# Kernel optimization log

Measured on AMD Instinct MI355X. Metric: run time of the kernel, lower is better.

## Reference

```python
import math
import jax, jax.numpy as jnp
from jax import lax
import numpy as np

D_MODEL = 1024
BATCH = 16
SEQ = 256
DEPTH = 2
DEC_BATCH = 4
DEC_SEQ = 2048
PAST_LEN = 256

GRID_W = 64
HEAD_DIM = 64
N_HEADS_A = 8
N_KV_A = 2
REP_A = N_HEADS_A // N_KV_A
N_HEADS_C = 4
SSM_WIDTH = 256
SSM_GROUP = 16
SSM_GROUPS = SSM_WIDTH // SSM_GROUP
SSM_STATE = 64
NA_WIN_R = 8
NA_WIN_C = 16
Q_BLOCK = 128
D_FF = -(-8 * D_MODEL // (3 * 256)) * 256
ROPE_THETA = 10000.0
ROT_HALF = HEAD_DIM // 2
ROT_FREQS = ROT_HALF // 2
WIDTH_A = N_HEADS_A * HEAD_DIM
KV_WIDTH_A = N_KV_A * HEAD_DIM
WIDTH_C = N_HEADS_C * HEAD_DIM
N_BRANCH = 3
IN_WIDTH = WIDTH_A + 2 * KV_WIDTH_A + SSM_WIDTH + 3 * WIDTH_C + N_BRANCH * D_MODEL
EPS = 1e-6


F32 = jnp.float32


def rms_norm(x, g):
    x32 = x.astype(F32)
    y = x32 * lax.rsqrt(jnp.mean(x32 * x32, axis=-1, keepdims=True) + EPS) * g.astype(F32)
    return y.astype(x.dtype)


def adaln(cvec, lp):
    m = jax.nn.silu(cvec) @ lp["w_mod"] + lp["b_mod"]
    return jnp.split(m, 6, axis=-1)


def modulate(h, shift, scale):
    return h * (1 + scale[:, None, :]) + shift[:, None, :]


def axial_rope_tables(L):
    t = jnp.arange(L)
    row = (t // GRID_W).astype(F32)
    col = (t % GRID_W).astype(F32)
    inv = 1.0 / (ROPE_THETA ** (jnp.arange(ROT_FREQS, dtype=F32) / ROT_FREQS))
    ar = row[:, None] * inv[None]
    ac = col[:, None] * inv[None]
    return jnp.cos(ar), jnp.sin(ar), jnp.cos(ac), jnp.sin(ac)


def _rot(xs, cos, sin):
    x1, x2 = xs[..., :ROT_FREQS], xs[..., ROT_FREQS:]
    return jnp.concatenate([x1 * cos - x2 * sin, x2 * cos + x1 * sin], axis=-1)


def apply_axial_rope(x, tables):
    cr, sr, cc, sc = tables
    shp = (x.shape[1],) + (1,) * (x.ndim - 3) + (ROT_FREQS,)
    cr, sr, cc, sc = (a.reshape(shp) for a in (cr, sr, cc, sc))
    x32 = x.astype(F32)
    out = jnp.concatenate([_rot(x32[..., :ROT_HALF], cr, sr), _rot(x32[..., ROT_HALF:], cc, sc)], axis=-1)
    return out.astype(x.dtype)


def blocked_attention(q, k, v):
    bsz, lq, g, r, hd = q.shape
    nb = lq // Q_BLOCK
    qb = jnp.moveaxis(q.reshape(bsz, nb, Q_BLOCK, g, r, hd), 1, 0)
    scale = HEAD_DIM ** -0.5

    def block(qi):
        s = jnp.einsum('bqgrd,bkgd->bgrqk', qi, k).astype(F32) * scale
        p = jax.nn.softmax(s, axis=-1).astype(v.dtype)
        return jnp.einsum('bgrqk,bkgd->bqgrd', p, v)

    o = lax.map(block, qb)
    return jnp.moveaxis(o, 0, 1).reshape(bsz, lq, g, r, hd)


def neighborhood_attention(q, k, v, ck, cv, bias_table):
    bsz, L, H, hd = q.shape
    rows = L // GRID_W
    wr = min(NA_WIN_R, rows)
    wc = NA_WIN_C
    nw = wr * wc
    t = jnp.arange(L)
    r = t // GRID_W
    col = t % GRID_W
    rs = jnp.clip(r - wr // 2, 0, rows - wr)
    cs = jnp.clip(col - wc // 2, 0, GRID_W - wc)
    kr = rs[:, None] + jnp.arange(wr)[None]
    kc = cs[:, None] + jnp.arange(wc)[None]
    idx = (kr[:, :, None] * GRID_W + kc[:, None, :]).reshape(L, nw)
    dr = kr - r[:, None] + (NA_WIN_R - 1)
    dc = kc - col[:, None] + (NA_WIN_C - 1)
    bias = bias_table[:, dr[:, :, None], dc[:, None, :]].reshape(H, L, nw)
    nb = L // Q_BLOCK
    qb = jnp.moveaxis(q.reshape(bsz, nb, Q_BLOCK, H, hd), 1, 0)
    ib = idx.reshape(nb, Q_BLOCK, nw)
    bb = jnp.moveaxis(bias.reshape(H, nb, Q_BLOCK, nw), 1, 0)
    scale = HEAD_DIM ** -0.5

    def block(args):
        qi, ii, bi = args
        kg = jnp.take(k, ii, axis=1)
        vg = jnp.take(v, ii, axis=1)
        s_loc = jnp.einsum('bqhd,bqwhd->bhqw', qi, kg).astype(F32) * scale + bi[None].astype(F32)
        s_ctx = jnp.einsum('bqhd,bkhd->bhqk', qi, ck).astype(F32) * scale
        p = jax.nn.softmax(jnp.concatenate([s_loc, s_ctx], axis=-1), axis=-1).astype(v.dtype)
        return (jnp.einsum('bhqw,bqwhd->bqhd', p[..., :nw], vg)
                + jnp.einsum('bhqk,bkhd->bqhd', p[..., nw:], cv))

    o = lax.map(block, (qb, ib, bb))
    return jnp.moveaxis(o, 0, 1).reshape(bsz, L, H, hd)


def _scan_combine(e1, e2):
    a1, b1 = e1
    a2, b2 = e2
    return a1 * a2, a2 * b1 + b2


def ssm_scan(u32, lam_re, lam_im, log_step, b_re, b_im, c_re, c_im, h0, reverse):
    step = jnp.exp(log_step.astype(F32))
    lam = lax.complex(lam_re.astype(F32), lam_im.astype(F32))
    lam_bar = jnp.exp(lam * step[:, None])
    b = lax.complex(b_re.astype(F32), b_im.astype(F32))
    b_bar = ((lam_bar - 1) / lam)[..., None] * b
    cmat = lax.complex(c_re.astype(F32), c_im.astype(F32))
    bu = jnp.einsum('blgc,gpc->blgp', u32.astype(jnp.complex64), b_bar)
    if reverse:
        bu = jnp.flip(bu, axis=1)
    bu = bu.at[:, 0].add(lam_bar[None] * h0)
    a = jnp.broadcast_to(lam_bar, bu.shape)
    _, h = lax.associative_scan(_scan_combine, (a, bu), axis=1)
    h_final = h[:, -1]
    if reverse:
        h = jnp.flip(h, axis=1)
    y = jnp.real(jnp.einsum('blgp,gcp->blgc', h, cmat))
    return y, h_final


def s5_mixer(u, lp, state):
    bsz, L, _ = u.shape
    u32 = u.astype(F32).reshape(bsz, L, SSM_GROUPS, SSM_GROUP)
    st = state.astype(F32)
    ys, finals = [], []
    for d in range(2):
        h0 = lax.complex(st[:, d, 0], st[:, d, 1])
        y, hf = ssm_scan(u32, lp["ssm_lam_re"][d], lp["ssm_lam_im"][d], lp["ssm_log_step"][d],
                         lp["ssm_b_re"][d], lp["ssm_b_im"][d], lp["ssm_c_re"][d], lp["ssm_c_im"][d],
                         h0, reverse=(d == 1))
        ys.append(y)
        finals.append(jnp.stack([jnp.real(hf), jnp.imag(hf)], axis=1))
    y = (ys[0] + ys[1]).reshape(bsz, L, SSM_WIDTH) + lp["ssm_d"].astype(F32) * u32.reshape(bsz, L, SSM_WIDTH)
    y = jax.nn.gelu(y)
    y = y * jax.nn.sigmoid(y @ lp["ssm_w_glu"].astype(F32))
    return y.astype(u.dtype), jnp.stack(finals, axis=1)


def project_inputs(h, lp):
    bsz, L, _ = h.shape
    p = h @ lp["w_in"]
    sizes = [WIDTH_A, KV_WIDTH_A, KV_WIDTH_A, SSM_WIDTH, WIDTH_C, WIDTH_C, WIDTH_C]
    offs = [int(o) for o in np.cumsum(sizes)]
    qa, ka, va, u, qc, kc, vc, g = jnp.split(p, offs, axis=-1)
    qa = rms_norm(qa.reshape(bsz, L, N_KV_A, REP_A, HEAD_DIM), lp["qn_g"])
    ka = rms_norm(ka.reshape(bsz, L, N_KV_A, HEAD_DIM), lp["kn_g"])
    va = va.reshape(bsz, L, N_KV_A, HEAD_DIM)
    qc = qc.reshape(bsz, L, N_HEADS_C, HEAD_DIM)
    kc = kc.reshape(bsz, L, N_HEADS_C, HEAD_DIM)
    vc = vc.reshape(bsz, L, N_HEADS_C, HEAD_DIM)
    g = g.reshape(bsz, L, N_BRANCH, D_MODEL)
    return qa, ka, va, u, qc, kc, vc, g


def merge_branches(oa, ob, oc, g, lp):
    bsz, L = oa.shape[:2]
    gs = jax.nn.sigmoid(g)
    merged = (gs[:, :, 0] * (oa.reshape(bsz, L, WIDTH_A) @ lp["w_br_a"])
              + gs[:, :, 1] * (ob @ lp["w_br_b"])
              + gs[:, :, 2] * (oc.reshape(bsz, L, WIDTH_C) @ lp["w_br_c"]))
    return merged @ lp["w_out"]


def swiglu(h, lp):
    gu = h @ lp["w_ffn_gu"]
    gt, up = jnp.split(gu, 2, axis=-1)
    return (jax.nn.silu(gt) * up) @ lp["w_ffn_d"]


def trunk_layer(x, cvec, lp, mix_fn):
    sh1, sc1, gt1, sh2, sc2, gt2 = adaln(cvec, lp)
    h = modulate(rms_norm(x, lp["norm1_g"]), sh1, sc1)
    qa, ka, va, u, qc, kc, vc, g = project_inputs(h, lp)
    oa, ob, oc, aux = mix_fn(qa, ka, va, u, qc, kc, vc)
    x = x + gt1[:, None, :] * merge_branches(oa, ob, oc, g, lp)
    h2 = modulate(rms_norm(x, lp["norm2_g"]), sh2, sc2)
    x = x + gt2[:, None, :] * swiglu(h2, lp)
    return x, aux


def setup_inputs(seed: int = 0) -> dict:
    key = jax.random.key(seed)
    ks = iter(jax.random.split(key, 48))
    nrm = lambda shape, s=1.0: jax.random.normal(next(ks), shape, F32) * s
    D = D_MODEL
    n_idx = jnp.arange(SSM_STATE, dtype=F32)
    inp = {}
    inp["x_prompt"] = nrm((BATCH, SEQ, D))
    inp["x_sample"] = nrm((DEC_BATCH, DEC_SEQ, D))
    inp["c"] = nrm((DEC_BATCH, D))
    inp["cache_ga_k"] = nrm((DEC_BATCH, DEPTH, PAST_LEN, N_KV_A, HEAD_DIM))
    inp["cache_ga_v"] = nrm((DEC_BATCH, DEPTH, PAST_LEN, N_KV_A, HEAD_DIM))
    inp["cache_na_k"] = nrm((DEC_BATCH, DEPTH, PAST_LEN, N_HEADS_C, HEAD_DIM))
    inp["cache_na_v"] = nrm((DEC_BATCH, DEPTH, PAST_LEN, N_HEADS_C, HEAD_DIM))
    inp["state_ssm"] = nrm((DEC_BATCH, DEPTH, 2, 2, SSM_GROUPS, SSM_STATE), 0.1)
    inp["c_ctx"] = nrm((D,))
    inp["w_mod"] = nrm((DEPTH, D, 6 * D), 0.5 * D ** -0.5)
    inp["b_mod"] = nrm((DEPTH, 6 * D), 0.02)
    inp["norm1_g"] = 1.0 + nrm((DEPTH, D), 0.01)
    inp["w_in"] = nrm((DEPTH, D, IN_WIDTH), D ** -0.5)
    inp["qn_g"] = 1.0 + nrm((DEPTH, HEAD_DIM), 0.01)
    inp["kn_g"] = 1.0 + nrm((DEPTH, HEAD_DIM), 0.01)
    inp["ssm_lam_re"] = -0.5 + nrm((DEPTH, 2, SSM_GROUPS, SSM_STATE), 0.01)
    inp["ssm_lam_im"] = math.pi * n_idx + nrm((DEPTH, 2, SSM_GROUPS, SSM_STATE), 0.01)
    inp["ssm_log_step"] = jax.random.uniform(next(ks), (DEPTH, 2, SSM_GROUPS), F32,
                                             minval=math.log(1e-3), maxval=math.log(1e-1))
    inp["ssm_b_re"] = nrm((DEPTH, 2, SSM_GROUPS, SSM_STATE, SSM_GROUP), (2 * SSM_GROUP) ** -0.5)
    inp["ssm_b_im"] = nrm((DEPTH, 2, SSM_GROUPS, SSM_STATE, SSM_GROUP), (2 * SSM_GROUP) ** -0.5)
    inp["ssm_c_re"] = nrm((DEPTH, 2, SSM_GROUPS, SSM_GROUP, SSM_STATE), SSM_STATE ** -0.5)
    inp["ssm_c_im"] = nrm((DEPTH, 2, SSM_GROUPS, SSM_GROUP, SSM_STATE), SSM_STATE ** -0.5)
    inp["ssm_d"] = nrm((DEPTH, SSM_WIDTH))
    inp["ssm_w_glu"] = nrm((DEPTH, SSM_WIDTH, SSM_WIDTH), SSM_WIDTH ** -0.5)
    inp["na_bias"] = nrm((DEPTH, N_HEADS_C, 2 * NA_WIN_R - 1, 2 * NA_WIN_C - 1), 0.02)
    inp["w_br_a"] = nrm((DEPTH, WIDTH_A, D), WIDTH_A ** -0.5)
    inp["w_br_b"] = nrm((DEPTH, SSM_WIDTH, D), SSM_WIDTH ** -0.5)
    inp["w_br_c"] = nrm((DEPTH, WIDTH_C, D), WIDTH_C ** -0.5)
    inp["w_out"] = nrm((DEPTH, D, D), D ** -0.5)
    inp["norm2_g"] = 1.0 + nrm((DEPTH, D), 0.01)
    inp["w_ffn_gu"] = nrm((DEPTH, D, 2 * D_FF), D ** -0.5)
    inp["w_ffn_d"] = nrm((DEPTH, D_FF, D), D_FF ** -0.5)
    inp["final_g"] = 1.0 + nrm((D,), 0.01)
    return inp
# ... rest of the reference not shown
```

## Files before the change

kernel.hip:

```cpp
#include <hip/hip_runtime.h>
#include <hip/hip_cooperative_groups.h>
#include <hip/hip_bf16.h>
#include <cstdio>
#include <cstdint>
namespace cg = cooperative_groups;

#ifndef MK_MULTI
#define MK_MULTI 0
#endif

namespace pg8 {
#define PG8_LAS __attribute__((address_space(3)))
typedef unsigned short bf16_t;
typedef short bf16x8 __attribute__((ext_vector_type(8)));
typedef float f32x4 __attribute__((ext_vector_type(4)));
typedef unsigned u32x4 __attribute__((ext_vector_type(4)));
constexpr int BM = 256, BK = 64, HALF = 128, HTB = HALF * BK * 2  , STAGE_BYTES = 8 * HTB, NXCD = 8, WGM = 8;

__host__ __device__ __forceinline__ int lds_byte(int r, int c) { const int st = (r >> 4) * 2 + (c >> 5), rr = r & 15, cc = c & 31, ob = rr * 64 + cc * 2; return st * 1024 + (ob ^ (((ob >> 9) & 1) << 5)); }
__host__ __device__ __forceinline__ void stage_rc(int b, int& R, int& C) { const int st = b / 1024, sb = b % 1024, swz = sb ^ (((sb >> 9) & 1) << 5); R = (st >> 1) * 16 + swz / 64; C = (st & 1) * 32 + (swz % 64) / 2; }
__host__ __device__ __forceinline__ int perm32(int rho) { const int n = rho >> 4, i = rho & 15; return 8 * (i >> 2) + 4 * n + (i & 3); }

struct Unit { int pm, pn; };
struct Gemm { const bf16_t* A; const bf16_t* Bt; int M, N, K; };
// ... 421 lines not shown
                asm volatile("" ::: "memory");
            }
    }
};

struct EpiGlu {
    static constexpr bool PERM = false, AFTER_DRAIN = false;
    bf16* OB;
    __device__ __forceinline__ void operator()(const f32x4 (&acc)[2][2][4][2], const Unit& u, int wr, int wc, int fr_, int fq_) const {
        const int ln_ = FRESH_LANE(), fr = ln_ & 15, fq = ln_ >> 4;
#pragma unroll
        for (int ai = 0; ai < 2; ++ai)
#pragma unroll
            for (int m = 0; m < 4; ++m) {
                const int row = u.pm * 256 + ai * 128 + wr * 64 + m * 16 + fr;
                bf16* p = OB + (size_t)row * 256 + wc * 32 + 4 * fq;
#pragma unroll
                for (int bj = 0; bj < 2; ++bj)
#pragma unroll
                    for (int n = 0; n < 2; ++n) { bf16* q = p + bj * 128 + n * 16; const u32x2 yv = *(const u32x2*)q; const f32x4 a = acc[ai][bj][m][n];
                        const float y0 = bf2f(yv.x & 0xffffu), y1 = bf2f(yv.x >> 16), y2 = bf2f(yv.y & 0xffffu), y3 = bf2f(yv.y >> 16);
                        u32x2 w; w.x = cvtpk(y0 * sigmoidf_(a[0]), y1 * sigmoidf_(a[1])); w.y = cvtpk(y2 * sigmoidf_(a[2]), y3 * sigmoidf_(a[3])); *(u32x2*)q = w; }
                asm volatile("" ::: "memory");
            }
    }
};

template <int MODE> struct EpiBr {
    static constexpr bool PERM = false, AFTER_DRAIN = false;
    const bf16* G; bf16* MF; bf16* MG;
    __device__ __forceinline__ void operator()(const f32x4 (&acc)[2][2][4][2], const Unit& u, int wr, int wc, int fr_, int fq_) const {
        const int ln_ = FRESH_LANE(), fr = ln_ & 15, fq = ln_ >> 4;
        const int col0 = u.pn * 256 + wc * 32 + 4 * fq;
#pragma unroll
        for (int ai = 0; ai < 2; ++ai)
#pragma unroll
            for (int m = 0; m < 4; ++m) {
                const int row = u.pm * 256 + ai * 128 + wr * 64 + m * 16 + fr;
#pragma unroll
                for (int bj = 0; bj < 2; ++bj)
#pragma unroll
                    for (int n = 0; n < 2; ++n) { const int c = col0 + bj * 128 + n * 16; const u32x2 gv = *(const u32x2*)(G + (size_t)row * 3072 + c); const f32x4 a = acc[ai][bj][m][n];
                        f32x4 r = {bf2f(gv.x & 0xffffu) * a[0], bf2f(gv.x >> 16) * a[1], bf2f(gv.y & 0xffffu) * a[2], bf2f(gv.y >> 16) * a[3]};
                        bf16* mp = MF + (size_t)row * 1024 + c;
                        if (MODE >= 1) { const u32x2 mv = *(const u32x2*)mp; r[0] += bf2f(mv.x & 0xffffu); r[1] += bf2f(mv.x >> 16); r[2] += bf2f(mv.y & 0xffffu); r[3] += bf2f(mv.y >> 16); }
                        u32x2 w; w.x = cvtpk(r[0], r[1]); w.y = cvtpk(r[2], r[3]);
                        *(u32x2*)((MODE <= 1 ? mp : MG + (size_t)row * 1024 + c)) = w; }
                asm volatile("" ::: "memory");
            }
    }
};

namespace att {
constexpr int SLOTB = 8192, LDS_K = 0, LDS_V = 16384, LDS_WS = 32768, LDS_OST = 34816, LDS_BIAS = 67584;
constexpr float THR = 8.0f;
#define SBAR() __builtin_amdgcn_sched_barrier(0)
__device__ __forceinline__ void glds16(const void* gsrc, unsigned lds_dst) { unsigned keep;
    asm volatile("s_mov_b32 %0, m0\n\ts_mov_b32 m0, %2\n\ts_nop 0\n\tglobal_load_lds_dwordx4 %1, off\n\ts_mov_b32 m0, %0" : "=&s"(keep) : "v"(gsrc), "s"(lds_dst) : "memory"); }
#define WAIT_BAR0() asm volatile("s_waitcnt vmcnt(0) lgkmcnt(0)\n\ts_barrier" ::: "memory")
typedef LAS const char* lds_cptr;
__device__ __forceinline__ void qkt(f32x16& p0, f32x16& p1, lds_cptr kb, const bf16x8* qr, const f32x16& negm) {
#pragma unroll
    for (int d0 = 0; d0 < 4; ++d0) {
        const bf16x8 b0 = *(const LAS bf16x8*)(kb + d0 * 2048);
        const bf16x8 b1 = *(const LAS bf16x8*)(kb + d0 * 2048 + 512);
        if (d0 == 0) { p0 = __builtin_amdgcn_mfma_f32_32x32x16_bf16(b0, qr[0], negm, 0, 0, 0); p1 = __builtin_amdgcn_mfma_f32_32x32x16_bf16(b1, qr[0], negm, 0, 0, 0); }
        else { p0 = __builtin_amdgcn_mfma_f32_32x32x16_bf16(b0, qr[d0], p0, 0, 0, 0); p1 = __builtin_amdgcn_mfma_f32_32x32x16_bf16(b1, qr[d0], p1, 0, 0, 0); }
    }
}
__device__ __forceinline__ float rowmax(const f32x16& p0, const f32x16& p1) {
    float a = fmaxf(fmaxf(p0[0], p0[1]), p1[0]), b = fmaxf(fmaxf(p0[2], p0[3]), p1[1]); a = fmaxf(fmaxf(a, p1[2]), p1[3]);
#pragma unroll
    for (int r = 4; r < 16; r += 4) { a = fmaxf(fmaxf(a, p0[r]), p0[r + 1]); b = fmaxf(fmaxf(b, p0[r + 2]), p0[r + 3]); a = fmaxf(fmaxf(a, p1[r]), p1[r + 1]); b = fmaxf(fmaxf(b, p1[r + 2]), p1[r + 3]); }
    const float m = fmaxf(a, b);
    auto rr = __builtin_amdgcn_permlane32_swap(__float_as_uint(m), __float_as_uint(m), false, false);
    return fmaxf(__uint_as_float(rr[0]), __uint_as_float(rr[1]));
}
__device__ __forceinline__ void pv(f32x16* o, int vb, bf16x8 pa0, bf16x8 pa1, bf16x8 pa2, bf16x8 pa3) {
#pragma unroll
    for (int d0 = 0; d0 < 2; ++d0) { s16x4 lo[4], hi[4];
#pragma unroll
        for (int ks = 0; ks < 4; ++ks) {
            asm volatile("ds_read_b64_tr_b16 %0,%1 offset:%c2" : "=&v"(lo[ks]) : "v"(vb), "i"(d0 * 4096 + ks * 1024) : "memory");
            asm volatile("ds_read_b64_tr_b16 %0,%1 offset:%c2" : "=&v"(hi[ks]) : "v"(vb), "i"(d0 * 4096 + ks * 1024 + 512) : "memory"); }
        asm volatile("s_waitcnt lgkmcnt(0)" ::: "memory"); SBAR();
#define PK(k) (bf16x8){lo[k][0], lo[k][1], lo[k][2], lo[k][3], hi[k][0], hi[k][1], hi[k][2], hi[k][3]}
        o[d0] = __builtin_amdgcn_mfma_f32_32x32x16_bf16(pa0, PK(0), o[d0], 0, 0, 0);
        o[d0] = __builtin_amdgcn_mfma_f32_32x32x16_bf16(pa1, PK(1), o[d0], 0, 0, 0);
        o[d0] = __builtin_amdgcn_mfma_f32_32x32x16_bf16(pa2, PK(2), o[d0], 0, 0, 0);
        o[d0] = __builtin_amdgcn_mfma_f32_32x32x16_bf16(pa3, PK(3), o[d0], 0, 0, 0);
#undef PK
    }
}
template <bool NA>
__device__ __forceinline__ void attn_unit(const bf16* Qw, const bf16* Kc, const bf16* Vc, const bf16* Kl, const bf16* Vl, int NT,
                                          bf16* Ow, int opitch, char* shm, int qrow, int rlo, const float* biasg, const int wid) {
    const int lane = FRESH_LANE(), tid = wid * 64 + lane, r32 = lane & 31, hi = lane >> 5;
    const unsigned lds0 = (unsigned)(uintptr_t)shm;
    const lds_cptr shm3 = (lds_cptr)shm;
    LAS float* wsf = (LAS float*)(shm3 + LDS_WS) + wid * 64;
    LAS float* bias_s = (LAS float*)(shm3 + LDS_BIAS);
    if (NA) { if (tid < 465) bias_s[tid] = biasg[tid] * LOG2E; }
    const int koff = lane * 64 + wid * 8;
    const int voff = (16 * (wid & 3) + (lane >> 2)) * 64 + (wid >> 2) * 32 + (lane & 3) * 8;
    const unsigned kdst = lds0 + LDS_K + wid * 1024, vdst = lds0 + LDS_V + wid * 1024;
#define ATT_DMA(t, slot) do { const bf16* kt_ = (t) < 4 ? Kc + (t) * 4096 : Kl + ((t) - 4) * 4096; const bf16* vt_ = (t) < 4 ? Vc + (t) * 4096 : Vl + ((t) - 4) * 4096; \
        glds16(kt_ + koff, (unsigned)__builtin_amdgcn_readfirstlane(kdst + (slot))); glds16(vt_ + voff, (unsigned)__builtin_amdgcn_readfirstlane(vdst + (slot))); } while (0)
    ATT_DMA(0, 0);
    bf16x8 qr[4];
#pragma unroll
    for (int d0 = 0; d0 < 4; ++d0) qr[d0] = *(const bf16x8*)(Qw + (size_t)r32 * 64 + d0 * 16 + hi * 8);
    float mhat = 0.f, l_reg = 0.f; f32x16 o[2]; o[0] = f32x16{}; o[1] = f32x16{}; f32x16 negm = f32x16{};
    const lds_cptr kp0 = shm3 + LDS_K + hi * 1024 + r32 * 16;
    const int vb0 = (int)(lds0 + LDS_V) + ((lane >> 4) & 1) * 32 + (lane & 3) * 8 + (4 * hi + ((lane & 15) >> 2)) * 64;
    const int qc = (wid & 1) * 32 + r32, cs = clampi(qc - 8, 0, 48), rs = clampi(qrow - 4, 0, 24);
    for (int t = 0; t < NT; ++t) {
        WAIT_BAR0();
        const int slot = (t & 1) * SLOTB;
        if (t + 1 < NT) ATT_DMA(t + 1, SLOTB - slot);
        f32x16 p0, p1;
        qkt(p0, p1, kp0 + slot, qr, negm);
        if (NA && t >= 4) {
            const int kr = rlo + t - 4;
            if (kr < rs || kr >= rs + 8) {
#pragma unroll
                for (int r = 0; r < 16; ++r) { p0[r] = -INFINITY; p1[r] = -INFINITY; }
            } else {
                const LAS float* brow = bias_s + (kr - qrow + 7) * 31;
#pragma unroll
                for (int r = 0; r < 16; ++r) {
                    const int kc = crow(r, hi);
                    const int i0 = clampi(kc - qc + 15, 0, 30), i1 = clampi(kc + 32 - qc + 15, 0, 30);
                    const float b0 = brow[i0], b1 = brow[i1];
                    p0[r] = ((unsigned)(kc - cs) < 16u) ? p0[r] + b0 : -INFINITY;
                    p1[r] = ((unsigned)(kc + 32 - cs) < 16u) ? p1[r] + b1 : -INFINITY;
                }
            }
        }
        const float rm = rowmax(p0, p1);
        if (t == 0 || __any(rm > THR)) {
            const float dl = (t == 0) ? rm : fmaxf(rm, 0.f);
            mhat += dl;
#pragma unroll
            for (int r = 0; r < 16; ++r) { p0[r] -= dl; p1[r] -= dl; negm[r] = -mhat; }
            if (t > 0) {
                const float f = __builtin_amdgcn_exp2f(-dl); l_reg *= f;
                if (hi == 0) wsf[r32] = f;
                asm volatile("s_waitcnt lgkmcnt(0)" ::: "memory");
#pragma unroll
                for (int r = 0; r < 16; ++r) { const float fr_ = wsf[crow(r, hi)]; o[0][r] *= fr_; o[1][r] *= fr_; }
                asm volatile("s_waitcnt lgkmcnt(0)" ::: "memory");
            }
        }
        float sacc = 0.f;
#pragma unroll
        for (int r = 0; r < 16; ++r) { p0[r] = __builtin_amdgcn_exp2f(p0[r]); p1[r] = __builtin_amdgcn_exp2f(p1[r]); sacc += p0[r] + p1[r]; }
        l_reg += sacc;
        u32x4 pw0, pw1, pw2, pw3;
        pw0 = (u32x4){cvtpk(p0[0], p0[1]), cvtpk(p0[2], p0[3]), cvtpk(p0[4], p0[5]), cvtpk(p0[6], p0[7])};
        pw1 = (u32x4){cvtpk(p0[8], p0[9]), cvtpk(p0[10], p0[11]), cvtpk(p0[12], p0[13]), cvtpk(p0[14], p0[15])};
        pw2 = (u32x4){cvtpk(p1[0], p1[1]), cvtpk(p1[2], p1[3]), cvtpk(p1[4], p1[5]), cvtpk(p1[6], p1[7])};
        pw3 = (u32x4){cvtpk(p1[8], p1[9]), cvtpk(p1[10], p1[11]), cvtpk(p1[12], p1[13]), cvtpk(p1[14], p1[15])};
        SBAR();
        pv(o, vb0 + slot, __builtin_bit_cast(bf16x8, pw0), __builtin_bit_cast(bf16x8, pw1), __builtin_bit_cast(bf16x8, pw2), __builtin_bit_cast(bf16x8, pw3));
    }
    { auto rr = __builtin_amdgcn_permlane32_swap(__float_as_uint(l_reg), __float_as_uint(l_reg), false, false); l_reg = __uint_as_float(rr[0]) + __uint_as_float(rr[1]); }
    if (hi == 0) wsf[32 + r32] = l_reg; asm volatile("s_waitcnt lgkmcnt(0)" ::: "memory");
    float rli[16];
#pragma unroll
    for (int r = 0; r < 16; ++r) rli[r] = __builtin_amdgcn_rcpf(wsf[32 + crow(r, hi)]);
    { LAS bf16* stg = (LAS bf16*)(shm3 + LDS_OST) + wid * 2048;
#pragma unroll
      for (int r = 0; r < 16; ++r) { const int orow = crow(r, hi);
#pragma unroll
          for (int d0 = 0; d0 < 2; ++d0) stg[orow * 64 + d0 * 32 + r32] = (bf16)(cvtpk(o[d0][r] * rli[r], 0.f) & 0xffffu); }
      asm volatile("s_waitcnt lgkmcnt(0)" ::: "memory");
#pragma unroll
      for (int i = 0; i < 4; ++i) { const int row = i * 8 + (lane >> 3), ch = lane & 7; const u32x4 v = *(const LAS u32x4*)(stg + row * 64 + ch * 8); *(u32x4*)(Ow + (size_t)row * opitch + ch * 8) = v; } }
    asm volatile("s_waitcnt vmcnt(0) lgkmcnt(0)\n\ts_barrier" ::: "memory");
#undef ATT_DMA
}
#undef SBAR
#undef WAIT_BAR0
}

struct SsmArgs { const float *lam_re, *lam_im, *log_step, *b_re, *b_im, *c_re, *c_im, *dskip;
                 const float* U; float* YF; bf16* OB; float* F; const float* h0; float* out_ssm; int layer; };
constexpr int SSM_PITCH = 132, SSM_WAVE_BYTES = 32 * SSM_PITCH * 4, LCH = 128, NLCH = 2048 / LCH;
template <int KIND, bool SECOND>
__device__ __forceinline__ void ssm_dir(const SsmArgs& A, int b, int g, int d, int k, LAS float* buf) {
    const int lane = FRESH_LANE();
    const int hi = lane >> 5, l31 = lane & 31, fr = lane & 15, fq = lane >> 4;
    const int gd = d * 16 + g;
    constexpr int CH = KIND == 0 ? 256 : LCH, NSC = CH / 32, L = KIND == 0 ? 256 : 2048;
    const int seqrow0 = KIND == 0 ? b * 256 : 4096 + b * 2048;
    const float step = expf(A.log_step[gd]);
    float ar[2], ai[2], cr[2], ci[2];
#pragma unroll
    for (int q = 0; q < 2; ++q) { const int p = l31 + 32 * q; const float lr = A.lam_re[gd * 64 + p], li = A.lam_im[gd * 64 + p];
        const float e = expf(lr * step); float s, c; sincosf(li * step, &s, &c); ar[q] = e * c; ai[q] = e * s;
        const float den = 1.0f / (lr * lr + li * li), xr = ar[q] - 1.0f; cr[q] = (xr * lr + ai[q] * li) * den; ci[q] = (ai[q] * lr - xr * li) * den; }
    float Bf[4][8];
#pragma unroll
    for (int q = 0; q < 2; ++q) { const int p = l31 + 32 * q; const float* br = A.b_re + ((size_t)gd * 64 + p) * 16; const float* bi = A.b_im + ((size_t)gd * 64 + p) * 16;
#pragma unroll
        for (int c4 = 0; c4 < 4; ++c4) { const f32x4 r = *(const f32x4*)(br + 4 * c4), im = *(const f32x4*)(bi + 4 * c4);
#pragma unroll
            for (int h2 = 0; h2 < 2; ++h2) { const float re_ = hi ? r[2 * h2 + 1] : r[2 * h2], im_ = hi ? im[2 * h2 + 1] : im[2 * h2];
                Bf[q][2 * c4 + h2] = cr[q] * re_ - ci[q] * im_; Bf[2 + q][2 * c4 + h2] = cr[q] * im_ + ci[q] * re_; } } }
    bf16x8 Cf[4];
    if (KIND != 1) {
#pragma unroll
        for (int ks = 0; ks < 4; ++ks) { const float* cp = (ks < 2 ? A.c_re : A.c_im) + ((size_t)gd * 16 + fr) * 64 + 32 * (ks & 1) + 8 * fq; const float sg = ks < 2 ? 1.0f : -1.0f;
            const f32x4 c0 = *(const f32x4*)cp * sg, c1 = *(const f32x4*)(cp + 4) * sg;
            Cf[ks] = __builtin_bit_cast(bf16x8, (u32x4){cvtpk(c0[0], c0[1]), cvtpk(c0[2], c0[3]), cvtpk(c1[0], c1[1]), cvtpk(c1[2], c1[3])}); }
    }
    const float sar = hi ? ar[1] : ar[0], sai = hi ? ai[1] : ai[0];
    float hr = 0.f, hm = 0.f;
    if (KIND == 2) {
        const size_t so = ((((size_t)(b * 2 + A.layer) * 2 + d) * 2) * 16 + g) * 64 + lane;
        hr = A.h0[so]; hm = A.h0[so + 16 * 64];
        float pr = sar, pi = sai;
#pragma unroll
        for (int i = 0; i < 7; ++i) { const float nr = pr * pr - pi * pi, ni = 2.0f * pr * pi; pr = nr; pi = ni; }
        static_assert(LCH == 128, "power");
        const float* Fp = A.F + ((((size_t)(b * 16 + g) * 2 + d) * NLCH) * 2) * 64 + lane;
        float fre[NLCH - 1], fim[NLCH - 1];
#pragma unroll
        for (int kk = 0; kk < NLCH - 1; ++kk) { fre[kk] = Fp[(size_t)kk * 128]; fim[kk] = Fp[(size_t)kk * 128 + 64]; }
#pragma unroll
        for (int kk = 0; kk < NLCH - 1; ++kk) if (kk < k) { const float nr = pr * hr - pi * hm + fre[kk], ni = pr * hm + pi * hr + fim[kk]; hr = nr; hm = ni; }
    }
    float dsk = 0.f; if (KIND != 1 && SECOND) dsk = A.dskip[g * 16 + fr];
    f32x4 un[4];
    { const int s = CH * k + l31; const int t = d ? L - 1 - s : s; const float* up = A.U + (size_t)(seqrow0 + t) * 256 + g * 16;
#pragma unroll
// ... 4 lines not shown
#pragma unroll
        for (int c4 = 0; c4 < 4; ++c4) { ua[2 * c4] = hi ? un[c4][1] : un[c4][0]; ua[2 * c4 + 1] = hi ? un[c4][3] : un[c4][2]; }
        if (sc + 1 < NSC) { const int s = s0 + 32 + l31; const int t = d ? L - 1 - s : s; const float* up = A.U + (size_t)(seqrow0 + t) * 256 + g * 16;
#pragma unroll
            for (int c4 = 0; c4 < 4; ++c4) un[c4] = *(const f32x4*)(up + 4 * c4); }
#pragma unroll
        for (int n = 0; n < 4; ++n) { f32x16 D = f32x16{};
#pragma unroll
            for (int kk = 0; kk < 8; ++kk) D = __builtin_amdgcn_mfma_f32_32x32x2f32(ua[kk], Bf[n][kk], D, 0, 0, 0);
#pragma unroll
            for (int r = 0; r < 16; ++r) buf[crow(r, hi) * SSM_PITCH + 32 * n + l31] = D[r]; }
        { float sre[32], sim[32];
#pragma unroll
          for (int j = 0; j < 32; ++j) { sre[j] = buf[j * SSM_PITCH + lane]; sim[j] = buf[j * SSM_PITCH + 64 + lane]; }
#pragma unroll
          for (int j = 0; j < 32; ++j) { const float nr = fmaf(sar, hr, fmaf(-sai, hm, sre[j])), ni = fmaf(sar, hm, fmaf(sai, hr, sim[j])); hr = nr; hm = ni; sre[j] = hr; sim[j] = hm; }
          if (KIND != 1) {
#pragma unroll
              for (int j = 0; j < 32; ++j) { buf[j * SSM_PITCH + lane] = sre[j]; buf[j * SSM_PITCH + 64 + lane] = sim[j]; } } }
        if (KIND != 1) {
            size_t oo[2][4]; float yv[2][4], uv[2][4];
#pragma unroll
            for (int rt = 0; rt < 2; ++rt)
#pragma unroll
                for (int r = 0; r < 4; ++r) { const int s = s0 + 16 * rt + 4 * fq + r; const int t = d ? L - 1 - s : s; oo[rt][r] = (size_t)(seqrow0 + t) * 256 + g * 16 + fr;
                    if (SECOND) { yv[rt][r] = A.YF[oo[rt][r]]; uv[rt][r] = A.U[oo[rt][r]]; } }
            f32x4 acc2[2];
#pragma unroll
            for (int rt = 0; rt < 2; ++rt) { f32x4 acc = {0.f, 0.f, 0.f, 0.f};
#pragma unroll
                for (int ks = 0; ks < 4; ++ks) { const LAS float* hp = buf + (16 * rt + fr) * SSM_PITCH + 32 * ks + 8 * fq; const f32x4 h0 = *(const LAS f32x4*)hp, h1 = *(const LAS f32x4*)(hp + 4);
                    const bf16x8 ahh = __builtin_bit_cast(bf16x8, (u32x4){cvtpk(h0[0], h0[1]), cvtpk(h0[2], h0[3]), cvtpk(h1[0], h1[1]), cvtpk(h1[2], h1[3])});
                    acc = __builtin_amdgcn_mfma_f32_16x16x32_bf16(ahh, Cf[ks], acc, 0, 0, 0); }
                acc2[rt] = acc; }
#pragma unroll
            for (int rt = 0; rt < 2; ++rt)
#pragma unroll
                for (int r = 0; r < 4; ++r) {
                    if (!SECOND) A.YF[oo[rt][r]] = acc2[rt][r];
                    else { const float v = acc2[rt][r] + yv[rt][r] + dsk * uv[rt][r]; const float q = 0.5f * v * (1.0f + tanhf(0.7978845608028654f * (v + 0.044715f * v * v * v)));
                           A.OB[oo[rt][r]] = (bf16)(cvtpk(q, 0.f) & 0xffffu); } }
        }
    }
    if (KIND == 0) { const size_t so = ((((size_t)(b * 2 + A.layer) * 2 + d) * 2) * 16 + g) * 64 + lane; A.out_ssm[so] = hr; A.out_ssm[so + 16 * 64] = hm; }
    if (KIND == 1) { const size_t fo = ((((size_t)(b * 16 + g) * 2 + d) * NLCH + k) * 2) * 64 + lane; A.F[fo] = hr; A.F[fo + 64] = hm; }
}
template <int KIND> __device__ __forceinline__ void ssm_both(const SsmArgs& A, int b, int g, int c, LAS float* buf) {
    ssm_dir<KIND, false>(A, b, g, 0, c, buf);
    asm volatile("s_waitcnt vmcnt(0)" ::: "memory");
    ssm_dir<KIND, true>(A, b, g, 1, (KIND == 0 ? 0 : NLCH - 1 - c), buf);
}

__device__ __forceinline__ void norm_mod_rows(const float* xc, const float* xl, const float* g, const float* mod, int sh_off, int sc_off, bf16* H, int gw, int NGW, int lane) {
    for (int row = gw; row < M_TOK; row += NGW) {
        const float* xr = row < 4096 ? xc + (size_t)row * 1024 : xl + (size_t)(row - 4096) * 1024;
        const int cv = row < 4096 ? 0 : 1 + ((row - 4096) >> 11);
        f32x4 v[4]; float ss = 0.f;
#pragma unroll
        for (int j = 0; j < 4; ++j) { v[j] = *(const f32x4*)(xr + 4 * (lane + 64 * j)); ss += (v[j][0] * v[j][0] + v[j][1] * v[j][1]) + (v[j][2] * v[j][2] + v[j][3] * v[j][3]); }
        const float rstd = rsqrtf(wave_sum(ss) * (1.0f / 1024.0f) + EPS);
        const float* mp = mod + cv * 6144;
#pragma unroll
        for (int j = 0; j < 4; ++j) { const int c = 4 * (lane + 64 * j); const f32x4 gg = *(const f32x4*)(g + c), sc = *(const f32x4*)(mp + sc_off + c), sh = *(const f32x4*)(mp + sh_off + c);
            const f32x4 o = v[j] * rstd * gg * (sc + 1.0f) + sh; u32x2 w; w.x = cvtpk(o[0], o[1]); w.y = cvtpk(o[2], o[3]); *(u32x2*)(H + (size_t)row * 1024 + c) = w; }
    }
}
__device__ __forceinline__ void final_norm_rows(float* x, const float* g, int gw, int NGW, int lane) {
    for (int row = gw; row < M_TOK; row += NGW) {
        float* xr = x + (size_t)row * 1024;
        f32x4 v[4]; float ss = 0.f;
#pragma unroll
        for (int j = 0; j < 4; ++j) { v[j] = *(const f32x4*)(xr + 4 * (lane + 64 * j)); ss += (v[j][0] * v[j][0] + v[j][1] * v[j][1]) + (v[j][2] * v[j][2] + v[j][3] * v[j][3]); }
        const float rstd = rsqrtf(wave_sum(ss) * (1.0f / 1024.0f) + EPS);
#ifdef DBG_SCALE_S
        const float dsc = row >= 4096 ? DBG_SCALE_S : DBG_SCALE_P;
#else
        const float dsc = 1.0f;
#endif
#pragma unroll
        for (int j = 0; j < 4; ++j) { const int c = 4 * (lane + 64 * j); *(f32x4*)(xr + c) = v[j] * (rstd * dsc) * *(const f32x4*)(g + c); }
    }
}

__device__ __forceinline__ int maprow(int mode, int n) {
    if (mode == 1) { const int lc = n & 255; return (n & ~255) + 128 * ((lc >> 5) & 1) + 32 * (lc >> 6) + (lc & 31); }
    if (mode == 2) { if (n < DFF) return 256 * (n >> 7) + (n & 127); const int n2 = n - DFF; return 256 * (n2 >> 7) + 128 + (n2 & 127); }
    return n;
}
__device__ __forceinline__ void transpose_item(const float* W, int K, int N, bf16* WT, int mode, LAS float* scr, int item, int lane) {
    const int nblk = N / 32, kb = item / nblk, nb = item % nblk, k0 = 64 * kb, n0 = 32 * nb;
#pragma unroll
    for (int i = 0; i < 32; ++i) { const int kk = 2 * i + (lane >> 5); scr[kk * 33 + (lane & 31)] = W[(size_t)(k0 + kk) * N + n0 + (lane & 31)]; }
    asm volatile("s_waitcnt lgkmcnt(0)" ::: "memory");
    const int c = lane & 7;
#pragma unroll
    for (int j = 0; j < 4; ++j) { const int n = (lane >> 3) + 8 * j; const LAS float* s = scr + (8 * c) * 33 + n;
        u32x4 o; o.x = cvtpk(s[0 * 33], s[1 * 33]); o.y = cvtpk(s[2 * 33], s[3 * 33]); o.z = cvtpk(s[4 * 33], s[5 * 33]); o.w = cvtpk(s[6 * 33], s[7 * 33]);
        *(u32x4*)(WT + (size_t)maprow(mode, n0 + n) * K + k0 + 8 * c) = o; }
    asm volatile("s_waitcnt lgkmcnt(0)" ::: "memory");
}

struct Args { const float* in[33]; float* out; unsigned char* ws; int ph_lo, ph_hi; };
constexpr int N_PHASES = 20;

__global__ void __launch_bounds__(512, 2) mega_fwd(Args args) {
    extern __shared__ __attribute__((aligned(16))) unsigned char lds[];
    LAS unsigned char* L = (LAS unsigned char*)lds;
    cg::grid_group grid = cg::this_grid();
    unsigned* barw = (unsigned*)(args.ws + WS_BAR);
    volatile LAS unsigned* bst = (volatile LAS unsigned*)((LAS unsigned char*)lds + LDS_BYTES - 64);
    if (threadIdx.x == 0) { bst[0] = 0u; bst[1] = 0u; }
    if (blockIdx.x == 0) { for (int i = threadIdx.x; i < XCD_BAR_WORDS; i += 512) barw[i] = 0u; if (threadIdx.x < 64) ((unsigned*)(args.ws + WS_FLAG))[threadIdx.x] = 0u; }
    __syncthreads();
    XcdBarrier xbar; xbar.bar = barw; xbar.x = 0; xbar.st = bst;
    const int wave0 = __builtin_amdgcn_readfirstlane(threadIdx.x >> 6);
#ifdef DBG_XSYNC
    for (int i = 0; i < DBG_XSYNC; ++i) grid.sync();
// ... 57 lines not shown
                    src = (isv ? args.in[6] : args.in[5]) + ((((size_t)(b * 2 + l) * 256 + t) * 4 + h) * 64 + d); dst = (isv ? CKCV : CKCK) + e; }
                const f32x4 a = *(const f32x4*)src, c = *(const f32x4*)(src + 4);
                *(u32x4*)dst = (u32x4){cvtpk(a[0], a[1]), cvtpk(a[2], a[3]), cvtpk(c[0], c[1]), cvtpk(c[2], c[3])};
            }
            LAS float* scr = (LAS float*)(L + wave * 8448);
            for (int it = gw; it < 15424; it += NGW) {
                const int l = it / 7712; int r = it % 7712;
                if (r < 2432) { transpose_item(args.in[12] + (size_t)l * DM * NIN, DM, NIN, (bf16*)(ws + W_IN) + (size_t)l * NIN * DM, 1, scr, r, lane); continue; } r -= 2432;
                if (r < 256) { transpose_item(args.in[25] + (size_t)l * 512 * DM, 512, DM, (bf16*)(ws + W_BRA) + (size_t)l * DM * 512, 0, scr, r, lane); continue; } r -= 256;
                if (r < 128) { transpose_item(args.in[26] + (size_t)l * 256 * DM, 256, DM, (bf16*)(ws + W_BRB) + (size_t)l * DM * 256, 0, scr, r, lane); continue; } r -= 128;
                if (r < 128) { transpose_item(args.in[27] + (size_t)l * 256 * DM, 256, DM, (bf16*)(ws + W_BRC) + (size_t)l * DM * 256, 0, scr, r, lane); continue; } r -= 128;
                if (r < 512) { transpose_item(args.in[28] + (size_t)l * DM * DM, DM, DM, (bf16*)(ws + W_OUT) + (size_t)l * DM * DM, 0, scr, r, lane); continue; } r -= 512;
                if (r < 2816) { transpose_item(args.in[30] + (size_t)l * DM * NGU, DM, NGU, (bf16*)(ws + W_GU) + (size_t)l * NGU * DM, 2, scr, r, lane); continue; } r -= 2816;
                if (r < 1408) { transpose_item(args.in[31] + (size_t)l * DFF * DM, DFF, DM, (bf16*)(ws + W_FD) + (size_t)l * DM * DFF, 0, scr, r, lane); continue; } r -= 1408;
                transpose_item(args.in[23] + (size_t)l * 256 * 256, 256, 256, (bf16*)(ws + W_GLU) + (size_t)l * 256 * 256, 0, scr, r, lane);
            }
            __syncthreads();
#ifdef DBG_DUP_P0
            }
#endif
            continue;
        }
        const float* const PAR = (const float*)(ws + WS_PAR);
        if (ph == N_PHASES - 1) { const int lane = FRESH_LANE(); final_norm_rows(out, PAR + P_FING, gw, NGW, lane); continue; }
        const int l = (ph - 1) / 9, sp = (ph - 1) % 9;
        const float* modl = MOD + (size_t)l * 5 * 6144;
        const float* xc_in = args.in[0]; const float* xl_in = args.in[1];
        const float* xc_cur = out; const float* xl_cur = out + (size_t)4096 * 1024;
        pg8::StaticOrder S;
        switch (sp) {
        case 0: {
            const bool first = (l == 0); const int lane = FRESH_LANE();
            norm_mod_rows(first ? xc_in : xc_cur, first ? xl_in : xl_cur, PAR + P_N1G + l * 1024, modl, 0, 1024, Hb, gw, NGW, lane);
        } break;
        case 1: {
            pg8::Gemm g{Hb, (const bf16*)(ws + W_IN) + (size_t)l * NIN * DM, M_TOK, NIN, DM}; S.init(M_TOK, NIN, G, bx);
            EpiIn E{ws, out, l};

#ifndef CUT_IN
            pg8::gemm_phase<EpiIn, pg8::StaticOrder, true, true>(L, g, S, E, wave);
#endif

        } break;
        case 2: {
            SsmArgs SA{PAR + P_LAMR + l * 2048, PAR + P_LAMI + l * 2048, PAR + P_LSTEP + l * 32, PAR + P_BRE + (size_t)l * 32768, PAR + P_BIM + (size_t)l * 32768, PAR + P_CRE + (size_t)l * 32768, PAR + P_CIM + (size_t)l * 32768,
                       PAR + P_SSMD + l * 256, Ub, YF, OB, SSMF, PAR + P_SSM0, out + O_SSM, l};
            volatile LAS unsigned* qslot = (volatile LAS unsigned*)((LAS unsigned char*)lds + LDS_BYTES - 32);
            for (;;) {
                __syncthreads();
                if (wave == 0 && FRESH_LANE() == 0) qslot[0] = __hip_atomic_fetch_add(FLAGS + 56 + l, 1u, __ATOMIC_RELAXED, __HIP_MEMORY_SCOPE_AGENT);
                __syncthreads();
                int item = (int)qslot[0]; item = __builtin_amdgcn_readfirstlane(item);
                if (item >= 864) break;
                if (item >= 256) { if (item < 288) item += 128; else if (item < 416) item -= 32; }
                if (item < 256) {
                    const int b = item >> 6, h = (item >> 3) & 7, qb = item & 7, kvh = h >> 2;
                    const bf16* Qw = QA + ((size_t)4096 * 8 + (size_t)(b * 8 + h) * 2048 + qb * 256 + wave * 32) * 64;
                    const size_t co = ((size_t)((l * 4 + b) * 2 + kvh) * 256) * 64, lo = ((size_t)4096 * 2 + (size_t)(b * 2 + kvh) * 2048) * 64;
                    bf16* Ow = OA + ((size_t)4096 + b * 2048 + qb * 256 + wave * 32) * 512 + h * 64;
                    att::attn_unit<false>(Qw, CKAK + co, CKAV + co, KA + lo, VA + lo, 36, Ow, 512, (char*)lds, 0, 0, nullptr, wave);
                } else if (item < 384) {
                    const int i = item - 256, b = i >> 5, h = (i >> 3) & 3, qb = i & 7, r0 = 4 * qb;
                    const int rlo = clampi(r0 - 4, 0, 24), rhi = clampi(r0 - 1, 0, 24) + 7, NT = 4 + rhi - rlo + 1;
                    const bf16* Qw = QC + ((size_t)4096 * 4 + (size_t)(b * 4 + h) * 2048 + qb * 256 + wave * 32) * 64;
                    const size_t co = ((size_t)((l * 4 + b) * 4 + h) * 256) * 64, lo = ((size_t)4096 * 4 + (size_t)(b * 4 + h) * 2048 + rlo * 64) * 64;
                    bf16* Ow = OC + ((size_t)4096 + b * 2048 + qb * 256 + wave * 32) * 256 + h * 64;
                    att::attn_unit<true>(Qw, CKCK + co, CKCV + co, KC + lo, VC + lo, NT, Ow, 256, (char*)lds, r0 + (wave >> 1), rlo, PAR + P_NAB + (size_t)(l * 4 + h) * 465, wave);
                } else if (item < 416) {
                    const int wu = (item - 384) * 8 + wave;
                    ssm_both<0>(SA, wu >> 4, wu & 15, 0, (LAS float*)(L + wave * SSM_WAVE_BYTES));
                    asm volatile("s_waitcnt vmcnt(0) lgkmcnt(0)" ::: "memory"); __syncthreads();
                } else if (item < 672) {
                    const int wu = (item - 416) * 8 + wave;
                    ssm_dir<1, false>(SA, wu >> 9, (wu >> 5) & 15, (wu >> 4) & 1, wu & 15, (LAS float*)(L + wave * SSM_WAVE_BYTES));
                    asm volatile("s_waitcnt vmcnt(0) lgkmcnt(0)" ::: "memory"); __syncthreads();
                } else if (item < 800) {
                    const int i = item - 672, b = i >> 3, h = i & 7, kvh = h >> 2;
                    const bf16* Qw = QA + ((size_t)(b * 8 + h) * 256 + wave * 32) * 64;
                    const size_t co = ((size_t)(b * 2 + kvh) * 256) * 64;
                    bf16* Ow = OA + ((size_t)b * 256 + wave * 32) * 512 + h * 64;
                    att::attn_unit<false>(Qw, KA + co, VA + co, KA, VA, 4, Ow, 512, (char*)lds, 0, 0, nullptr, wave);
                } else {
                    const int i = item - 800, b = i >> 2, h = i & 3;
                    const bf16* Qw = QC + ((size_t)(b * 4 + h) * 256 + wave * 32) * 64;
                    const size_t co = ((size_t)(b * 4 + h) * 256) * 64;
                    bf16* Ow = OC + ((size_t)b * 256 + wave * 32) * 256 + h * 64;
                    att::attn_unit<false>(Qw, KC + co, VC + co, KC, VC, 4, Ow, 256, (char*)lds, 0, 0, nullptr, wave);
                }
            }
        } break;
        case 3: {
            SsmArgs SA{PAR + P_LAMR + l * 2048, PAR + P_LAMI + l * 2048, PAR + P_LSTEP + l * 32, PAR + P_BRE + (size_t)l * 32768, PAR + P_BIM + (size_t)l * 32768, PAR + P_CRE + (size_t)l * 32768, PAR + P_CIM + (size_t)l * 32768,
                       PAR + P_SSMD + l * 256, Ub, YF, OB, SSMF, PAR + P_SSM0, out + O_SSM, l};
            for (int wu = wave * G + bx; wu < 1024; wu += 8 * G) ssm_both<2>(SA, wu >> 8, (wu >> 4) & 15, wu & 15, (LAS float*)(L + wave * SSM_WAVE_BYTES));
            asm volatile("s_waitcnt vmcnt(0) lgkmcnt(0)" ::: "memory");
            __syncthreads();
        } break;
        case 4: {
            pg8::StaticOrder SG; SG.init(M_TOK, 256, G, bx); Unit ug;
            if (SG.next(0, ug)) {
                pg8::Gemm g{OB, (const bf16*)(ws + W_GLU) + (size_t)l * 256 * 256, M_TOK, 256, 256};
                EpiGlu E{OB};
                pg8::gemm_phase<EpiGlu, pg8::StaticOrder, true, true>(L, g, SG, E, wave);
                asm volatile("s_waitcnt vmcnt(0)" ::: "memory");
                __syncthreads();
                if (wave == 0) { __builtin_amdgcn_fence(__ATOMIC_RELEASE, "agent"); asm volatile("s_waitcnt vmcnt(0)" ::: "memory");
                    if (FRESH_LANE() == 0) __hip_atomic_store(FLAGS + ug.pm, (unsigned)(l + 1), __ATOMIC_RELAXED, __HIP_MEMORY_SCOPE_AGENT); }
// ... 64 lines not shown
```

Before: 1.689 ms.

## Triple-buffer attention K/V DMA, pair rows in norm-mod, reorder mixer work queue

The attention unit moves from a double-buffered to a triple-buffered K/V LDS ring. It prefetches two tiles ahead and waits with vmcnt(2), so a tile's load overlaps two iterations of compute instead of one. The LDS offsets are shifted to make room, which raises LDS use per block. The modulated RMSNorm now handles two rows per wave per iteration to raise memory-level parallelism, and the mixer work-queue item remapping is reordered so different item types (SSM, neighbourhood attention, GQA) start in a different order for better load balance.

```diff
diff --git a/kernel.hip b/kernel.hip
--- a/kernel.hip
+++ b/kernel.hip
@@ -497,12 +497,13 @@
 };
 
 namespace att {
-constexpr int SLOTB = 8192, LDS_K = 0, LDS_V = 16384, LDS_WS = 32768, LDS_OST = 34816, LDS_BIAS = 67584;
+constexpr int SLOTB = 8192, LDS_K = 0, LDS_V = 24576, LDS_WS = 49152, LDS_OST = 51200, LDS_BIAS = 83968;
 constexpr float THR = 8.0f;
 #define SBAR() __builtin_amdgcn_sched_barrier(0)
 __device__ __forceinline__ void glds16(const void* gsrc, unsigned lds_dst) { unsigned keep;
     asm volatile("s_mov_b32 %0, m0\n\ts_mov_b32 m0, %2\n\ts_nop 0\n\tglobal_load_lds_dwordx4 %1, off\n\ts_mov_b32 m0, %0" : "=&s"(keep) : "v"(gsrc), "s"(lds_dst) : "memory"); }
 #define WAIT_BAR0() asm volatile("s_waitcnt vmcnt(0) lgkmcnt(0)\n\ts_barrier" ::: "memory")
+#define WAIT_BAR2() asm volatile("s_waitcnt vmcnt(2) lgkmcnt(0)\n\ts_barrier" ::: "memory")
 typedef LAS const char* lds_cptr;
 __device__ __forceinline__ void qkt(f32x16& p0, f32x16& p1, lds_cptr kb, const bf16x8* qr, const f32x16& negm) {
 #pragma unroll
@@ -551,7 +552,7 @@
     const unsigned kdst = lds0 + LDS_K + wid * 1024, vdst = lds0 + LDS_V + wid * 1024;
 #define ATT_DMA(t, slot) do { const bf16* kt_ = (t) < 4 ? Kc + (t) * 4096 : Kl + ((t) - 4) * 4096; const bf16* vt_ = (t) < 4 ? Vc + (t) * 4096 : Vl + ((t) - 4) * 4096; \
         glds16(kt_ + koff, (unsigned)__builtin_amdgcn_readfirstlane(kdst + (slot))); glds16(vt_ + voff, (unsigned)__builtin_amdgcn_readfirstlane(vdst + (slot))); } while (0)
-    ATT_DMA(0, 0);
+    ATT_DMA(0, 0); ATT_DMA(1, SLOTB);
     bf16x8 qr[4];
 #pragma unroll
     for (int d0 = 0; d0 < 4; ++d0) qr[d0] = *(const bf16x8*)(Qw + (size_t)r32 * 64 + d0 * 16 + hi * 8);
@@ -559,10 +560,10 @@
     const lds_cptr kp0 = shm3 + LDS_K + hi * 1024 + r32 * 16;
     const int vb0 = (int)(lds0 + LDS_V) + ((lane >> 4) & 1) * 32 + (lane & 3) * 8 + (4 * hi + ((lane & 15) >> 2)) * 64;
     const int qc = (wid & 1) * 32 + r32, cs = clampi(qc - 8, 0, 48), rs = clampi(qrow - 4, 0, 24);
+    int slot = 0, s_nxt = SLOTB, s_nn = 2 * SLOTB;
     for (int t = 0; t < NT; ++t) {
-        WAIT_BAR0();
-        const int slot = (t & 1) * SLOTB;
-        if (t + 1 < NT) ATT_DMA(t + 1, SLOTB - slot);
+        if (t == 0 || t + 1 >= NT) WAIT_BAR0(); else WAIT_BAR2();
+        if (t + 2 < NT) ATT_DMA(t + 2, s_nn);
         f32x16 p0, p1;
         qkt(p0, p1, kp0 + slot, qr, negm);
         if (NA && t >= 4) {
@@ -608,6 +609,7 @@
         pw3 = (u32x4){cvtpk(p1[8], p1[9]), cvtpk(p1[10], p1[11]), cvtpk(p1[12], p1[13]), cvtpk(p1[14], p1[15])};
         SBAR();
         pv(o, vb0 + slot, __builtin_bit_cast(bf16x8, pw0), __builtin_bit_cast(bf16x8, pw1), __builtin_bit_cast(bf16x8, pw2), __builtin_bit_cast(bf16x8, pw3));
+        { const int tmp_ = slot; slot = s_nxt; s_nxt = s_nn; s_nn = tmp_; }
     }
     { auto rr = __builtin_amdgcn_permlane32_swap(__float_as_uint(l_reg), __float_as_uint(l_reg), false, false); l_reg = __uint_as_float(rr[0]) + __uint_as_float(rr[1]); }
     if (hi == 0) wsf[32 + r32] = l_reg; asm volatile("s_waitcnt lgkmcnt(0)" ::: "memory");
@@ -627,6 +629,7 @@
 }
 #undef SBAR
 #undef WAIT_BAR0
+#undef WAIT_BAR2
 }
 
 struct SsmArgs { const float *lam_re, *lam_im, *log_step, *b_re, *b_im, *c_re, *c_im, *dskip;
@@ -737,17 +740,21 @@
 }
 
 __device__ __forceinline__ void norm_mod_rows(const float* xc, const float* xl, const float* g, const float* mod, int sh_off, int sc_off, bf16* H, int gw, int NGW, int lane) {
-    for (int row = gw; row < M_TOK; row += NGW) {
-        const float* xr = row < 4096 ? xc + (size_t)row * 1024 : xl + (size_t)(row - 4096) * 1024;
-        const int cv = row < 4096 ? 0 : 1 + ((row - 4096) >> 11);
-        f32x4 v[4]; float ss = 0.f;
-#pragma unroll
-        for (int j = 0; j < 4; ++j) { v[j] = *(const f32x4*)(xr + 4 * (lane + 64 * j)); ss += (v[j][0] * v[j][0] + v[j][1] * v[j][1]) + (v[j][2] * v[j][2] + v[j][3] * v[j][3]); }
-        const float rstd = rsqrtf(wave_sum(ss) * (1.0f / 1024.0f) + EPS);
-        const float* mp = mod + cv * 6144;
-#pragma unroll
-        for (int j = 0; j < 4; ++j) { const int c = 4 * (lane + 64 * j); const f32x4 gg = *(const f32x4*)(g + c), sc = *(const f32x4*)(mp + sc_off + c), sh = *(const f32x4*)(mp + sh_off + c);
-            const f32x4 o = v[j] * rstd * gg * (sc + 1.0f) + sh; u32x2 w; w.x = cvtpk(o[0], o[1]); w.y = cvtpk(o[2], o[3]); *(u32x2*)(H + (size_t)row * 1024 + c) = w; }
+    for (int row0 = gw; row0 < M_TOK; row0 += 2 * NGW) {
+        const int row1 = row0 + NGW; const bool has1 = row1 < M_TOK;
+        const float* xr0 = row0 < 4096 ? xc + (size_t)row0 * 1024 : xl + (size_t)(row0 - 4096) * 1024;
+        const float* xr1 = has1 ? (row1 < 4096 ? xc + (size_t)row1 * 1024 : xl + (size_t)(row1 - 4096) * 1024) : xr0;
+        f32x4 v0[4], v1[4]; float s0 = 0.f, s1 = 0.f;
+#pragma unroll
+        for (int j = 0; j < 4; ++j) { v0[j] = *(const f32x4*)(xr0 + 4 * (lane + 64 * j)); v1[j] = *(const f32x4*)(xr1 + 4 * (lane + 64 * j)); }
+#pragma unroll
+        for (int j = 0; j < 4; ++j) { s0 += (v0[j][0] * v0[j][0] + v0[j][1] * v0[j][1]) + (v0[j][2] * v0[j][2] + v0[j][3] * v0[j][3]); s1 += (v1[j][0] * v1[j][0] + v1[j][1] * v1[j][1]) + (v1[j][2] * v1[j][2] + v1[j][3] * v1[j][3]); }
+        const float rstd0 = rsqrtf(wave_sum(s0) * (1.0f / 1024.0f) + EPS), rstd1 = rsqrtf(wave_sum(s1) * (1.0f / 1024.0f) + EPS);
+        const float* mp0 = mod + (row0 < 4096 ? 0 : 1 + ((row0 - 4096) >> 11)) * 6144; const float* mp1 = mod + (row1 < 4096 ? 0 : 1 + (((has1 ? row1 : row0) - 4096) >> 11)) * 6144;
+#pragma unroll
+        for (int j = 0; j < 4; ++j) { const int c = 4 * (lane + 64 * j); const f32x4 gg = *(const f32x4*)(g + c);
+            { const f32x4 sc = *(const f32x4*)(mp0 + sc_off + c), sh = *(const f32x4*)(mp0 + sh_off + c); const f32x4 o = v0[j] * rstd0 * gg * (sc + 1.0f) + sh; u32x2 w; w.x = cvtpk(o[0], o[1]); w.y = cvtpk(o[2], o[3]); *(u32x2*)(H + (size_t)row0 * 1024 + c) = w; }
+            if (has1) { const f32x4 sc = *(const f32x4*)(mp1 + sc_off + c), sh = *(const f32x4*)(mp1 + sh_off + c); const f32x4 o = v1[j] * rstd1 * gg * (sc + 1.0f) + sh; u32x2 w; w.x = cvtpk(o[0], o[1]); w.y = cvtpk(o[2], o[3]); *(u32x2*)(H + (size_t)row1 * 1024 + c) = w; } }
     }
 }
 __device__ __forceinline__ void final_norm_rows(float* x, const float* g, int gw, int NGW, int lane) {
@@ -911,7 +918,7 @@
                 __syncthreads();
                 int item = (int)qslot[0]; item = __builtin_amdgcn_readfirstlane(item);
                 if (item >= 864) break;
-                if (item >= 256) { if (item < 288) item += 128; else if (item < 416) item -= 32; }
+                if (item < 32) item += 384; else if (item < 288) item -= 32; else if (item < 416) item -= 32; else if (item < 608) item += 256; else item -= 192;
                 if (item < 256) {
                     const int b = item >> 6, h = (item >> 3) & 7, qb = item & 7, kvh = h >> 2;
                     const bf16* Qw = QA + ((size_t)4096 * 8 + (size_t)(b * 8 + h) * 2048 + qb * 256 + wave * 32) * 64;
```

Result: faster. 1.597 ms (-5.4%).
